# Optimization experiments

Measured on AMD Instinct MI355X. Metric: run time of the kernel, lower is better.

Reference implementation:

```python
"""Interleaved hybrid decoder trunk: 4 pre-RMSNorm residual layers cycling three causal token mixers.

Layer i uses token mixer (i mod 3) and is followed by a SwiGLU FFN:
  0: short gated convolution (LFM2-style)  y = W_out(B * conv3(C * h)), with [B|C|h] = x W_in
  1: Griffin recurrent block: GeLU gate branch * RG-LRU(conv4(x W_x)), associative scan over positions
  2: multi-head latent attention (DeepSeek-V3 style) with QK-norm and a shared decoupled rotary key
  3: short gated convolution (own parameters)
Inputs:  x (BATCH, SEQ, D_MODEL) float32, positions (BATCH, SEQ) int32, plus parameters
         stacked per mixer type (leading dim = number of layers using that mixer) or per layer.
Output:  residual stream (BATCH, SEQ, D_MODEL).
"""
import math
import jax, jax.numpy as jnp
from jax import lax

D_MODEL = 1024
BATCH = 8
SEQ = 4096
DEPTH = 4

N_MIXERS = 3
N_CONV_LAYERS = (DEPTH + 2) // 3
N_LRU_LAYERS = (DEPTH + 1) // 3
N_MLA_LAYERS = DEPTH // 3

CONV_WIDTH = 3

LRU_WIDTH = 1280
LRU_BLOCKS = 10
LRU_BLOCK_W = LRU_WIDTH // LRU_BLOCKS
LRU_CONV_WIDTH = 4
LRU_C = 8.0

MLA_HEADS = 8
Q_LORA_RANK = 384
KV_LORA_RANK = 256
QK_NOPE_DIM = 128
QK_ROPE_DIM = 64
V_HEAD_DIM = 128
ROPE_THETA = 10000.0
Q_BLOCK = 128

D_FF = ((8 * D_MODEL // 3 + 255) // 256) * 256

NORM_EPS = 1e-6


def rms_norm(x, g):
    xf = x.astype(jnp.float32)
    y = xf * lax.rsqrt(jnp.mean(xf * xf, axis=-1, keepdims=True) + NORM_EPS)
    return (y * g.astype(jnp.float32)).astype(x.dtype)


def causal_depthwise_conv(x, w):
    width, ch = w.shape
    return lax.conv_general_dilated(
        x, w[:, None, :].astype(x.dtype), window_strides=(1,),
        padding=[(width - 1, 0)], dimension_numbers=('NWC', 'WIO', 'NWC'),
        feature_group_count=ch)


def short_conv_mixer(xn, w_in, w_conv, w_out):
    b_gate, c_gate, h = jnp.split(xn @ w_in, 3, axis=-1)
    y = b_gate * causal_depthwise_conv(c_gate * h, w_conv)
    return y @ w_out


def rg_lru(xs, wa, ba, wx, bx, lam):
    bsz, seq, width = xs.shape
    xb = xs.reshape(bsz, seq, LRU_BLOCKS, LRU_BLOCK_W)
    r = jax.nn.sigmoid(jnp.einsum('bsnd,nde->bsne', xb, wa) + ba).reshape(bsz, seq, width)
    i = jax.nn.sigmoid(jnp.einsum('bsnd,nde->bsne', xb, wx) + bx).reshape(bsz, seq, width)
    log_a = LRU_C * r.astype(jnp.float32) * jax.nn.log_sigmoid(lam.astype(jnp.float32))
    a = jnp.exp(log_a)
    mult = jnp.sqrt(-jnp.expm1(2.0 * log_a))
    b = mult * (i * xs).astype(jnp.float32)

    def combine(left, right):
        a_l, b_l = left
        a_r, b_r = right
        return a_l * a_r, a_r * b_l + b_r

    _, h = lax.associative_scan(combine, (a, b), axis=1)
    return h.astype(xs.dtype)


def recurrent_mixer(xn, w_in, conv_w, conv_b, gate_a_w, gate_a_b, gate_x_w, gate_x_b, lam, w_out):
    gate_branch, rec_branch = jnp.split(xn @ w_in, 2, axis=-1)
    gate = jax.nn.gelu(gate_branch, approximate=True)
    rec = causal_depthwise_conv(rec_branch, conv_w) + conv_b
    h = rg_lru(rec, gate_a_w, gate_a_b, gate_x_w, gate_x_b, lam)
    return (gate * h) @ w_out


def apply_rope(t, cos, sin):
    half = t.shape[-1] // 2
    tf = t.astype(jnp.float32)
    t1, t2 = tf[..., :half], tf[..., half:]
    return jnp.concatenate([t1 * cos - t2 * sin, t2 * cos + t1 * sin], axis=-1).astype(t.dtype)


def mla_mixer(xn, cos, sin, w_down, q_norm, kv_norm, w_uq, w_ukv,
              qn_norm, qr_norm, kn_norm, kr_norm, w_o):
    bsz, seq, _ = xn.shape
    c = xn @ w_down
    c_q = c[..., :Q_LORA_RANK]
    c_kv = c[..., Q_LORA_RANK:Q_LORA_RANK + KV_LORA_RANK]
    k_rope = c[..., Q_LORA_RANK + KV_LORA_RANK:]

    q = (rms_norm(c_q, q_norm) @ w_uq).reshape(bsz, seq, MLA_HEADS, QK_NOPE_DIM + QK_ROPE_DIM)
    kv = (rms_norm(c_kv, kv_norm) @ w_ukv).reshape(bsz, seq, MLA_HEADS, QK_NOPE_DIM + V_HEAD_DIM)
    q_nope = rms_norm(q[..., :QK_NOPE_DIM], qn_norm)
    q_rope = apply_rope(rms_norm(q[..., QK_NOPE_DIM:], qr_norm), cos[:, :, None, :], sin[:, :, None, :])
    k_nope = rms_norm(kv[..., :QK_NOPE_DIM], kn_norm)
    v = kv[..., QK_NOPE_DIM:]
    k_rope = apply_rope(rms_norm(k_rope, kr_norm), cos, sin)

    scale = 1.0 / math.sqrt(QK_NOPE_DIM + QK_ROPE_DIM)
    n_blk = seq // Q_BLOCK

    def to_blocks(t):
        return t.reshape(bsz, n_blk, Q_BLOCK, *t.shape[2:]).transpose(1, 0, 2, 3, 4)

    k_idx = jnp.arange(seq)

    def attend(args):
        qn_b, qr_b, start = args
        s = (jnp.einsum('bqhd,bkhd->bhqk', qn_b, k_nope)
             + jnp.einsum('bqhr,bkr->bhqk', qr_b, k_rope)).astype(jnp.float32) * scale
        q_idx = start + jnp.arange(Q_BLOCK)
        mask = k_idx[None, :] <= q_idx[:, None]
        s = jnp.where(mask, s, jnp.finfo(jnp.float32).min)
        p = jax.nn.softmax(s, axis=-1).astype(v.dtype)
        return jnp.einsum('bhqk,bkhd->bqhd', p, v)

    starts = jnp.arange(n_blk, dtype=jnp.int32) * Q_BLOCK
    o = lax.map(attend, (to_blocks(q_nope), to_blocks(q_rope), starts))
    o = o.transpose(1, 0, 2, 3, 4).reshape(bsz, seq, MLA_HEADS * V_HEAD_DIM)
    return o @ w_o


def swiglu_ffn(xn, w_gu, w_down):
    gate, up = jnp.split(xn @ w_gu, 2, axis=-1)
    return (jax.nn.silu(gate) * up) @ w_down


def setup_inputs(seed: int = 0) -> dict:
    key = jax.random.key(seed)
    ks = iter(jax.random.split(key, 40))
    f32 = jnp.float32
    res = (2 * DEPTH) ** -0.5

    def nrm(shape, scale):
        return jax.random.normal(next(ks), shape, f32) * scale

    def gain(shape):
        return 1.0 + 0.05 * jax.random.normal(next(ks), shape, f32)

    x = jax.random.normal(next(ks), (BATCH, SEQ, D_MODEL), f32)
    offset = jax.random.randint(next(ks), (BATCH, 1), 0, 1024, dtype=jnp.int32)
    positions = offset + jnp.arange(SEQ, dtype=jnp.int32)[None, :]

    mix_norm = gain((DEPTH, D_MODEL))

    nA = N_CONV_LAYERS
    conv_w_in = nrm((nA, D_MODEL, 3 * D_MODEL), D_MODEL ** -0.5)
    conv_w = nrm((nA, CONV_WIDTH, D_MODEL), CONV_WIDTH ** -0.5)
    conv_w_out = nrm((nA, D_MODEL, D_MODEL), D_MODEL ** -0.5 * res)

    nB = N_LRU_LAYERS
    lru_w_in = nrm((nB, D_MODEL, 2 * LRU_WIDTH), D_MODEL ** -0.5)
    lru_conv_w = nrm((nB, LRU_CONV_WIDTH, LRU_WIDTH), LRU_CONV_WIDTH ** -0.5)
    lru_conv_b = nrm((nB, LRU_WIDTH), 0.01)
    lru_gate_a_w = nrm((nB, LRU_BLOCKS, LRU_BLOCK_W, LRU_BLOCK_W), LRU_BLOCK_W ** -0.5)
    lru_gate_a_b = nrm((nB, LRU_BLOCKS, LRU_BLOCK_W), 0.01)
    lru_gate_x_w = nrm((nB, LRU_BLOCKS, LRU_BLOCK_W, LRU_BLOCK_W), LRU_BLOCK_W ** -0.5)
    lru_gate_x_b = nrm((nB, LRU_BLOCKS, LRU_BLOCK_W), 0.01)
    a0 = jax.random.uniform(next(ks), (nB, LRU_WIDTH), f32, 0.9, 0.999)
    lru_lambda = jnp.log(a0) - jnp.log1p(-a0)
    lru_w_out = nrm((nB, LRU_WIDTH, D_MODEL), LRU_WIDTH ** -0.5 * res)

    nC = N_MLA_LAYERS
    mla_w_down = nrm((nC, D_MODEL, Q_LORA_RANK + KV_LORA_RANK + QK_ROPE_DIM), D_MODEL ** -0.5)
    mla_q_norm = gain((nC, Q_LORA_RANK))
    mla_kv_norm = gain((nC, KV_LORA_RANK))
    mla_w_uq = nrm((nC, Q_LORA_RANK, MLA_HEADS * (QK_NOPE_DIM + QK_ROPE_DIM)), Q_LORA_RANK ** -0.5)
    mla_w_ukv = nrm((nC, KV_LORA_RANK, MLA_HEADS * (QK_NOPE_DIM + V_HEAD_DIM)), KV_LORA_RANK ** -0.5)
    mla_qn_norm = gain((nC, QK_NOPE_DIM))
    mla_qr_norm = gain((nC, QK_ROPE_DIM))
    mla_kn_norm = gain((nC, QK_NOPE_DIM))
    mla_kr_norm = gain((nC, QK_ROPE_DIM))
    mla_w_o = nrm((nC, MLA_HEADS * V_HEAD_DIM, D_MODEL), (MLA_HEADS * V_HEAD_DIM) ** -0.5 * res)

    ffn_norm = gain((DEPTH, D_MODEL))
    ffn_w_gu = nrm((DEPTH, D_MODEL, 2 * D_FF), D_MODEL ** -0.5)
    ffn_w_down = nrm((DEPTH, D_FF, D_MODEL), D_FF ** -0.5 * res)

    return {'x': x, 'positions': positions, 'mix_norm': mix_norm,
            'conv_w_in': conv_w_in, 'conv_w': conv_w, 'conv_w_out': conv_w_out,
            'lru_w_in': lru_w_in, 'lru_conv_w': lru_conv_w, 'lru_conv_b': lru_conv_b,
            'lru_gate_a_w': lru_gate_a_w, 'lru_gate_a_b': lru_gate_a_b,
            'lru_gate_x_w': lru_gate_x_w, 'lru_gate_x_b': lru_gate_x_b,
            'lru_lambda': lru_lambda, 'lru_w_out': lru_w_out,
            'mla_w_down': mla_w_down, 'mla_q_norm': mla_q_norm, 'mla_kv_norm': mla_kv_norm,
            'mla_w_uq': mla_w_uq, 'mla_w_ukv': mla_w_ukv,
            'mla_qn_norm': mla_qn_norm, 'mla_qr_norm': mla_qr_norm,
            'mla_kn_norm': mla_kn_norm, 'mla_kr_norm': mla_kr_norm, 'mla_w_o': mla_w_o,
            'ffn_norm': ffn_norm, 'ffn_w_gu': ffn_w_gu, 'ffn_w_down': ffn_w_down}


def reference(x, positions, mix_norm, conv_w_in, conv_w, conv_w_out,
              lru_w_in, lru_conv_w, lru_conv_b, lru_gate_a_w, lru_gate_a_b,
              lru_gate_x_w, lru_gate_x_b, lru_lambda, lru_w_out,
              mla_w_down, mla_q_norm, mla_kv_norm, mla_w_uq, mla_w_ukv,
              mla_qn_norm, mla_qr_norm, mla_kn_norm, mla_kr_norm, mla_w_o,
              ffn_norm, ffn_w_gu, ffn_w_down):
    inv_freq = ROPE_THETA ** (-jnp.arange(0, QK_ROPE_DIM, 2, dtype=jnp.float32) / QK_ROPE_DIM)
    angle = positions.astype(jnp.float32)[..., None] * inv_freq
    cos, sin = jnp.cos(angle), jnp.sin(angle)

    h = x
    for i in range(DEPTH):
        kind, j = i % N_MIXERS, i // N_MIXERS
        xn = rms_norm(h, mix_norm[i])
        if kind == 0:
            y = short_conv_mixer(xn, conv_w_in[j], conv_w[j], conv_w_out[j])
        elif kind == 1:
            y = recurrent_mixer(xn, lru_w_in[j], lru_conv_w[j], lru_conv_b[j],
                                lru_gate_a_w[j], lru_gate_a_b[j], lru_gate_x_w[j],
                                lru_gate_x_b[j], lru_lambda[j], lru_w_out[j])
        else:
            y = mla_mixer(xn, cos, sin, mla_w_down[j], mla_q_norm[j], mla_kv_norm[j],
                          mla_w_uq[j], mla_w_ukv[j], mla_qn_norm[j], mla_qr_norm[j],
                          mla_kn_norm[j], mla_kr_norm[j], mla_w_o[j])
        h = h + y
        h = h + swiglu_ffn(rms_norm(h, ffn_norm[i]), ffn_w_gu[i], ffn_w_down[i])
    return h
```

## Files before the change

kernel.hip:

```cpp
#include <hip/hip_runtime.h>
#include <hip/hip_cooperative_groups.h>
#include <cstdio>
namespace cg = cooperative_groups;

#define LAS __attribute__((address_space(3)))
typedef unsigned short bf16_t;
typedef short bf16x8 __attribute__((ext_vector_type(8)));
typedef short s16x4 __attribute__((ext_vector_type(4)));
typedef float f32x2 __attribute__((ext_vector_type(2)));
typedef float f32x4 __attribute__((ext_vector_type(4)));
typedef float f32x16 __attribute__((ext_vector_type(16)));
typedef unsigned u32x2 __attribute__((ext_vector_type(2)));
typedef unsigned u32x4 __attribute__((ext_vector_type(4)));
typedef __bf16 bf2_t __attribute__((ext_vector_type(2)));

#define PROBE_MASK 0x0u
#define PROBE_SYNCS 0
#define PROBE_P0 0
constexpr int T = 32768, DM = 1024, SEQ = 4096, NBATCH = 8, DFF = 2816, LW = 1280;
constexpr int NTHREADS = 512;
constexpr float EPS = 1e-6f;
constexpr size_t MiB = 1ull << 20;
constexpr size_t OFF_WCIN = 0;
constexpr size_t OFF_WCOUT = 12 * MiB;
constexpr size_t OFF_WLIN = 16 * MiB;
constexpr size_t OFF_WLG = 21 * MiB;
constexpr size_t OFF_WLOUT = 22 * MiB + MiB / 4;
constexpr size_t OFF_WMD = 24 * MiB + 3 * MiB / 4;
constexpr size_t OFF_WUQ = 26 * MiB + MiB / 4;
constexpr size_t OFF_WUKV = 27 * MiB + 3 * MiB / 8;
constexpr size_t OFF_WO = 28 * MiB + 3 * MiB / 8;
constexpr size_t OFF_WGU = 31 * MiB;
constexpr size_t OFF_WDN = 75 * MiB;
constexpr size_t OFF_HB = 97 * MiB;
constexpr size_t OFF_SSQ = 161 * MiB;
constexpr size_t OFF_CL = OFF_SSQ + 11ull * T * 4;
constexpr size_t OFF_BAR = OFF_CL + 8192;
constexpr size_t OFF_R = 163 * MiB;
constexpr size_t OFF_ACT = OFF_R;
constexpr size_t OFF_U = OFF_R, OFF_BG = OFF_R + 64 * MiB, OFF_Y = OFF_R + 128 * MiB;
constexpr size_t OFF_GATE = OFF_R, OFF_RECB = OFF_R + 80 * MiB, OFF_XS = OFF_R + 160 * MiB, OFF_LA = OFF_R + 240 * MiB, OFF_CARRY = OFF_R + 320 * MiB;
constexpr size_t OFF_CBUF = OFF_R, OFF_OBUF = OFF_R, OFF_QB = OFF_R + 64 * MiB, OFF_KVB = OFF_R + 160 * MiB, OFF_KR = OFF_R + 288 * MiB;
constexpr size_t WS_NEED = OFF_R + 326 * MiB;

struct Params { const void* in[28]; float* out; unsigned char* ws; };
typedef const void* kptr_t;
typedef const __attribute__((address_space(4))) kptr_t* KA;
#define P_IN(i) (ka[(i)])
#define P_OUT ((float*)ka[28])
#define P_WS ((unsigned char*)ka[29])

__device__ __forceinline__ unsigned pk_bf16(float lo, float hi) { bf2_t v = __builtin_convertvector((f32x2){lo, hi}, bf2_t); return __builtin_bit_cast(unsigned, v); }
__device__ __forceinline__ float bf_lo(unsigned w) { return __uint_as_float(w << 16); }
__device__ __forceinline__ float bf_hi(unsigned w) { return __uint_as_float(w & 0xffff0000u); }
__device__ __forceinline__ float bf1(bf16_t b) { return __uint_as_float(((unsigned)b) << 16); }
__device__ __forceinline__ float wave_sum(float v) {
#pragma unroll
    for (int o = 32; o >= 1; o >>= 1) v += __shfl_xor(v, o);
    return v;
}
__device__ __forceinline__ int otid() { int t = threadIdx.x; asm volatile("" : "+v"(t)); return t; }
__device__ __forceinline__ int obid() { int t = blockIdx.x; asm volatile("" : "+s"(t)); return t; }
__device__ __forceinline__ int ogrid() { int t = gridDim.x; asm volatile("" : "+s"(t)); return t; }
__device__ __forceinline__ float fast_sigmoid(float x) { return __builtin_amdgcn_rcpf(1.0f + __expf(-x)); }

namespace pg8 {
constexpr int BM = 256, BK = 64, HALF = 128, HTB = HALF * BK * 2, STAGE_BYTES = 8 * HTB, NXCD = 8, WGM = 8;
__device__ __forceinline__ int lds_byte(int r, int c) { const int st = (r >> 4) * 2 + (c >> 5), rr = r & 15, cc = c & 31, ob = rr * 64 + cc * 2; return st * 1024 + (ob ^ (((ob >> 9) & 1) << 5)); }
__device__ __forceinline__ void stage_rc(int b, int& R, int& C) { const int st = b / 1024, sb = b % 1024, swz = sb ^ (((sb >> 9) & 1) << 5); R = (st >> 1) * 16 + swz / 64; C = (st & 1) * 32 + (swz % 64) / 2; }
__device__ __forceinline__ int perm32(int rho) { const int n = rho >> 4, i = rho & 15; return 8 * (i >> 2) + 4 * n + (i & 3); }
struct Unit { int pm, pn; };
struct Gemm { const bf16_t* A; const bf16_t* Bt; int M, N, K, lda, akoff; };
struct StaticOrder {
    int nM, nN, nwg, G, c;
    __device__ void init(int M, int N, int G_, int c_) { nM = M / BM; nN = N / BM; nwg = nM * nN; G = G_; c = c_; }
    __device__ bool next(int i, Unit& u) const {
        const long L = (long)i * G + c; if (L >= nwg) return false;
        int wgid = (int)L; { const int q = nwg / NXCD, r = nwg % NXCD, xcd = wgid % NXCD, off = wgid / NXCD; wgid = (xcd < r ? xcd * (q + 1) : r * (q + 1) + (xcd - r) * q) + off; }
        const int nig = WGM * nN, gid = wgid / nig, fm = gid * WGM, gsz = (nM - fm) < WGM ? (nM - fm) : WGM;
        u.pm = fm + ((wgid % nig) % gsz); u.pn = (wgid % nig) / gsz; return true;
    }
};

// ... 81 lines not shown
    PG8_WAIT_V(0);
    if (wr == 0) PG8_BAR;
    PG8_BAR;
#undef PG8_SA
#undef PG8_SB
#undef PG8_STAGE
#undef PG8_LDA
#undef PG8_LDB
#undef PG8_MMA
#undef PG8_WAIT_V
#undef PG8_WAIT_L
#undef PG8_BAR
#undef PG8_SCHED
}
}

struct EP {
    bf16_t* o0; bf16_t* o1; const void* q2; void* q3; void* q4; const void* q5;
    int ld0, ld1, split, mode, type; float inv_dim;
};
#define EP_RS(p) ((const float*)(p).q2)
#define EP_SSQ0(p) ((float*)(p).q3)
#define EP_SSQ1(p) ((float*)(p).q4)
#define EP_RESID(p) ((const float*)(p).q2)
#define EP_FOUT(p) ((float*)(p).q4)
#define EP_XS(p) ((const bf16_t*)(p).q2)
#define EP_BA(p) ((const float*)(p).q3)
#define EP_BX(p) ((const float*)(p).q4)
#define EP_CL(p) ((const float*)(p).q5)
__device__ __forceinline__ void load_rstd(const EP& p, int row0, float (&rstd)[2][4]) {
#pragma unroll
    for (int ai = 0; ai < 2; ++ai)
#pragma unroll
        for (int m = 0; m < 4; ++m) rstd[ai][m] = __builtin_amdgcn_rsqf(EP_RS(p)[row0 + ai * 128 + m * 16] * p.inv_dim + EPS);
}
__device__ __forceinline__ u32x4 pack8(const f32x4 a, const f32x4 b) { u32x4 w; w.x = pk_bf16(a[0], a[1]); w.y = pk_bf16(a[2], a[3]); w.z = pk_bf16(b[0], b[1]); w.w = pk_bf16(b[2], b[3]); return w; }

struct EpiAll {
    static constexpr bool PERM = true;
    EP p;
    __device__ __forceinline__ void operator()(const f32x4 (&acc)[2][2][4][2], const pg8::Unit& u, int wr, int wc, int fr, int fq) const {
        const int row0 = u.pm * 256 + wr * 64 + fr;
        if (p.type == 0) {
            float rstd[2][4]; load_rstd(p, row0, rstd);
            if (u.pn < p.split) {
                const int col = u.pn * 128 + wc * 32 + fq * 8;
#pragma unroll
// ... 40 lines not shown
                    for (int bj = 0; bj < 2; ++bj) {
                        f32x4 v0 = acc[ai][bj][m][0] * r, v1 = acc[ai][bj][m][1] * r;
                        if (gelu) {
#pragma unroll
                            for (int j = 0; j < 4; ++j) {
                                const float a = v0[j], b = v1[j];
                                v0[j] = a * fast_sigmoid(1.5957691216f * (a + 0.044715f * a * a * a));
                                v1[j] = b * fast_sigmoid(1.5957691216f * (b + 0.044715f * b * b * b));
                            }
                        }
                        sq[bj] = (v0[0] * v0[0] + v0[1] * v0[1]) + (v0[2] * v0[2] + v0[3] * v0[3]) + (v1[0] * v1[0] + v1[1] * v1[1]) + (v1[2] * v1[2] + v1[3] * v1[3]);
                        *(u32x4*)(ob + (size_t)row * ld + col + bj * 128) = pack8(v0, v1);
                    }
                    if (p.mode == 2) {
                        float s = (u.pn == 2) ? sq[0] : sq[0] + sq[1];
                        s += __shfl_xor(s, 16); s += __shfl_xor(s, 32);
                        if (fq == 0) atomicAdd((u.pn == 0 ? EP_SSQ0(p) : EP_SSQ1(p)) + row, s);
                    }
                }
        } else if (p.type == 2) {
            const int col0 = u.pn * 256 + wc * 32 + 8 * fq;
#pragma unroll
            for (int ai = 0; ai < 2; ++ai) {
                f32x4 rb[4][2][2];
#pragma unroll
                for (int m = 0; m < 4; ++m)
#pragma unroll
                    for (int bj = 0; bj < 2; ++bj) {
                        const float* rp = EP_RESID(p) + (size_t)(row0 + ai * 128 + m * 16) * DM + col0 + bj * 128;
                        rb[m][bj][0] = *(const f32x4*)rp; rb[m][bj][1] = *(const f32x4*)(rp + 4);
                    }
                asm volatile("" ::: "memory");
#pragma unroll
                for (int m = 0; m < 4; ++m) {
                    const int row = row0 + ai * 128 + m * 16; const size_t off = (size_t)row * DM + col0;
                    float s = 0.f;
#pragma unroll
                    for (int bj = 0; bj < 2; ++bj) {
                        const f32x4 o0 = rb[m][bj][0] + acc[ai][bj][m][0], o1 = rb[m][bj][1] + acc[ai][bj][m][1];
                        *(f32x4*)(EP_FOUT(p) + off + bj * 128) = o0; *(f32x4*)(EP_FOUT(p) + off + bj * 128 + 4) = o1;
                        *(u32x4*)(p.o0 + off + bj * 128) = pack8(o0, o1);
                        s += (o0[0] * o0[0] + o0[1] * o0[1]) + (o0[2] * o0[2] + o0[3] * o0[3]) + (o1[0] * o1[0] + o1[1] * o1[1]) + (o1[2] * o1[2] + o1[3] * o1[3]);
                    }
                    s += __shfl_xor(s, 16); s += __shfl_xor(s, 32);
                    if (fq == 0) atomicAdd(EP_SSQ0(p) + row, s);
                }
                asm volatile("" ::: "memory");
            }
        } else {
            const int col = u.pn * 128 + wc * 32 + fq * 8;
#pragma unroll
            for (int n = 0; n < 2; ++n) {
                const f32x4 ba = *(const f32x4*)(EP_BA(p) + col + 4 * n), bx = *(const f32x4*)(EP_BX(p) + col + 4 * n), cl = *(const f32x4*)(EP_CL(p) + col + 4 * n);
                u32x2 xw[2][4];
#pragma unroll
                for (int ai = 0; ai < 2; ++ai)
#pragma unroll
                    for (int m = 0; m < 4; ++m) xw[ai][m] = *(const u32x2*)(EP_XS(p) + (size_t)(row0 + ai * 128 + m * 16) * LW + col + 4 * n);
                asm volatile("" ::: "memory");
#pragma unroll
                for (int ai = 0; ai < 2; ++ai)
#pragma unroll
                    for (int m = 0; m < 4; ++m) {
                        const size_t off = (size_t)(row0 + ai * 128 + m * 16) * LW + col + 4 * n;
                        const float xv[4] = {bf_lo(xw[ai][m].x), bf_hi(xw[ai][m].x), bf_lo(xw[ai][m].y), bf_hi(xw[ai][m].y)};
                        f32x4 la, bb;
#pragma unroll
                        for (int j = 0; j < 4; ++j) {
// ... 24 lines not shown
    unsigned char* const ws = P_WS;
    const float* mixn = (const float*)P_IN(2); const float* ffnn = (const float*)P_IN(25);
        if (j < 2) { jb = Job{(const float*)P_IN(3) + (size_t)j * DM * 3072, DM, 3072, (bf16_t*)(ws + OFF_WCIN) + (size_t)j * 3072 * DM, 3072, mixn + (j == 0 ? 0 : 3) * DM, 2}; }
    else if (j < 4) { const int i = j - 2; jb = Job{(const float*)P_IN(5) + (size_t)i * DM * DM, DM, DM, (bf16_t*)(ws + OFF_WCOUT) + (size_t)i * DM * DM, DM, nullptr, 0}; }
    else if (j == 4) jb = Job{(const float*)P_IN(6), DM, 2 * LW, (bf16_t*)(ws + OFF_WLIN), 2 * LW, mixn + 1 * DM, 0};
    else if (j == 5) jb = Job{(const float*)P_IN(14), LW, DM, (bf16_t*)(ws + OFF_WLOUT), DM, nullptr, 0};
    else if (j == 6) jb = Job{(const float*)P_IN(15), DM, 704, (bf16_t*)(ws + OFF_WMD), 768, mixn + 2 * DM, 3};
    else if (j == 7) jb = Job{(const float*)P_IN(18), 384, 1536, (bf16_t*)(ws + OFF_WUQ), 1536, (const float*)P_IN(16), 0};
    else if (j == 8) jb = Job{(const float*)P_IN(19), 256, 2048, (bf16_t*)(ws + OFF_WUKV), 2048, (const float*)P_IN(17), 0};
    else if (j == 9) jb = Job{(const float*)P_IN(24), DM, DM, (bf16_t*)(ws + OFF_WO), DM, nullptr, 0};
    else if (j < 14) { const int i = j - 10; jb = Job{(const float*)P_IN(26) + (size_t)i * DM * 2 * DFF, DM, 2 * DFF, (bf16_t*)(ws + OFF_WGU) + (size_t)i * 2 * DFF * DM, 2 * DFF, ffnn + i * DM, 1}; }
    else { const int i = j - 14; jb = Job{(const float*)P_IN(27) + (size_t)i * DFF * DM, DFF, DM, (bf16_t*)(ws + OFF_WDN) + (size_t)i * DM * DFF, DM, nullptr, 0}; }
}
__device__ void phase0(KA ka, LAS unsigned char* lds) {
    unsigned char* const ws = P_WS;
    const int tid = otid(), G = ogrid(), bx = obid(), lane = tid & 63, wid = tid >> 6;
    { float* z = (float*)(ws + OFF_SSQ) + T; const int n = 10 * T; for (int i = bx * NTHREADS + tid; i < n; i += G * NTHREADS) z[i] = 0.f; }
    if (bx == 0) { unsigned* bw = (unsigned*)(ws + OFF_BAR); for (int i = tid; i < 3456; i += NTHREADS) bw[i] = 0u; }
    if (bx == 0) { const float* lam = (const float*)P_IN(13); float* cl = (float*)(ws + OFF_CL); for (int c = tid; c < LW; c += NTHREADS) cl[c] = -8.0f * 1.4426950408889634f * log1pf(expf(-lam[c])); }
    { bf16_t* wlg = (bf16_t*)(ws + OFF_WLG); const float* wa = (const float*)P_IN(9); const float* wx = (const float*)P_IN(11);
      for (int i = bx * NTHREADS + tid; i < 2560 * 256; i += G * NTHREADS) { const int k = i & 255, row = i >> 8, n = row >> 8, gsel = (row >> 7) & 1, e = row & 127;
          float v = 0.f; if ((k >> 7) == (n & 1)) v = (gsel ? wx : wa)[((size_t)n * 128 + (k & 127)) * 128 + e];
          wlg[i] = (bf16_t)(pk_bf16(v, 0.f) & 0xffffu); } }
    { const float* x = (const float*)P_IN(0); bf16_t* hb = (bf16_t*)(ws + OFF_HB); float* ssq = (float*)(ws + OFF_SSQ);
      for (int row = bx * 8 + wid; row < T; row += G * 8) { float s = 0.f;
#pragma unroll
          for (int i = 0; i < 4; ++i) { const f32x4 v = *(const f32x4*)(x + (size_t)row * DM + i * 256 + lane * 4); s += (v[0] * v[0] + v[1] * v[1]) + (v[2] * v[2] + v[3] * v[3]);
              u32x2 w; w.x = pk_bf16(v[0], v[1]); w.y = pk_bf16(v[2], v[3]); *(u32x2*)(hb + (size_t)row * DM + i * 256 + lane * 4) = w; }
          s = wave_sum(s); if (lane == 0) ssq[row] = s; } }
    LAS float* tile = (LAS float*)lds;
    for (int j = 0; j < 18; ++j) {
        Job jb; get_job(ka, j, jb);
        const int tk = jb.K / 64, tn = jb.ndst / 64, ntile = tk * tn;
        for (int t = bx; t < ntile; t += G) {
            const int k0 = (t % tk) * 64, n0 = (t / tk) * 64; const int sc = src_col(jb.perm, n0, jb.ldsrc);
            __syncthreads();
#pragma unroll
            for (int i = 0; i < 8; ++i) { const int k = i * 8 + (tid >> 6), n = tid & 63; tile[k * 65 + n] = sc >= 0 ? jb.src[(size_t)(k0 + k) * jb.ldsrc + sc + n] : 0.f; }
            __syncthreads();
            const int n = tid >> 3, kc = (tid & 7) * 8; float v[8];
#pragma unroll
            for (int i = 0; i < 8; ++i) v[i] = tile[(kc + i) * 65 + n] * (jb.gain ? jb.gain[k0 + kc + i] : 1.0f);
            u32x4 w; w.x = pk_bf16(v[0], v[1]); w.y = pk_bf16(v[2], v[3]); w.z = pk_bf16(v[4], v[5]); w.w = pk_bf16(v[6], v[7]);
            *(u32x4*)(jb.dst + (size_t)(n0 + n) * jb.K + k0 + kc) = w;
        }
    }
    __syncthreads();
}

__device__ void conv3_phase(KA ka, const float* cw) {
    unsigned char* const ws = P_WS;
    const bf16_t* U = (const bf16_t*)(ws + OFF_U); const bf16_t* BG = (const bf16_t*)(ws + OFF_BG); bf16_t* Y = (bf16_t*)(ws + OFF_Y);
    const int nitem = (T / 16) * 128;
    const int gstride = ogrid() * NTHREADS;
    for (int id = obid() * NTHREADS + otid(); id < nitem; id += gstride) {
        const int cgp = id & 127, rc = id >> 7, c0 = cgp * 8, t0 = rc * 16;
        float w0[8], w1[8], w2[8], um2[8], um1[8];
#pragma unroll
        for (int j = 0; j < 8; ++j) { w0[j] = cw[c0 + j]; w1[j] = cw[DM + c0 + j]; w2[j] = cw[2 * DM + c0 + j]; um2[j] = 0.f; um1[j] = 0.f; }
        if ((t0 & (SEQ - 1)) != 0) {
            const u32x4 a = *(const u32x4*)(U + (size_t)(t0 - 2) * DM + c0), b = *(const u32x4*)(U + (size_t)(t0 - 1) * DM + c0);
            um2[0] = bf_lo(a.x); um2[1] = bf_hi(a.x); um2[2] = bf_lo(a.y); um2[3] = bf_hi(a.y); um2[4] = bf_lo(a.z); um2[5] = bf_hi(a.z); um2[6] = bf_lo(a.w); um2[7] = bf_hi(a.w);
            um1[0] = bf_lo(b.x); um1[1] = bf_hi(b.x); um1[2] = bf_lo(b.y); um1[3] = bf_hi(b.y); um1[4] = bf_lo(b.z); um1[5] = bf_hi(b.z); um1[6] = bf_lo(b.w); um1[7] = bf_hi(b.w);
        }
#pragma unroll 4
        for (int r = 0; r < 16; ++r) {
// ... 22 lines not shown
        for (int j = 0; j < 8; ++j) { w0[j] = cw[c0 + j]; w1[j] = cw[LW + c0 + j]; w2[j] = cw[2 * LW + c0 + j]; w3[j] = cw[3 * LW + c0 + j]; bs[j] = cb[c0 + j]; x3[j] = 0.f; x2[j] = 0.f; x1[j] = 0.f; }
        if ((t0 & (SEQ - 1)) != 0) {
            const u32x4 a = *(const u32x4*)(R + (size_t)(t0 - 3) * LW + c0), b = *(const u32x4*)(R + (size_t)(t0 - 2) * LW + c0), c = *(const u32x4*)(R + (size_t)(t0 - 1) * LW + c0);
            x3[0] = bf_lo(a.x); x3[1] = bf_hi(a.x); x3[2] = bf_lo(a.y); x3[3] = bf_hi(a.y); x3[4] = bf_lo(a.z); x3[5] = bf_hi(a.z); x3[6] = bf_lo(a.w); x3[7] = bf_hi(a.w);
            x2[0] = bf_lo(b.x); x2[1] = bf_hi(b.x); x2[2] = bf_lo(b.y); x2[3] = bf_hi(b.y); x2[4] = bf_lo(b.z); x2[5] = bf_hi(b.z); x2[6] = bf_lo(b.w); x2[7] = bf_hi(b.w);
            x1[0] = bf_lo(c.x); x1[1] = bf_hi(c.x); x1[2] = bf_lo(c.y); x1[3] = bf_hi(c.y); x1[4] = bf_lo(c.z); x1[5] = bf_hi(c.z); x1[6] = bf_lo(c.w); x1[7] = bf_hi(c.w);
        }
#pragma unroll 4
        for (int r = 0; r < 16; ++r) {
            const size_t off = (size_t)(t0 + r) * LW + c0;
            const u32x4 a = *(const u32x4*)(R + off);
            const float xc[8] = {bf_lo(a.x), bf_hi(a.x), bf_lo(a.y), bf_hi(a.y), bf_lo(a.z), bf_hi(a.z), bf_lo(a.w), bf_hi(a.w)};
            float y[8];
#pragma unroll
            for (int j = 0; j < 8; ++j) { y[j] = bs[j] + w0[j] * x3[j] + w1[j] * x2[j] + w2[j] * x1[j] + w3[j] * xc[j]; x3[j] = x2[j]; x2[j] = x1[j]; x1[j] = xc[j]; }
            u32x4 w; w.x = pk_bf16(y[0], y[1]); w.y = pk_bf16(y[2], y[3]); w.z = pk_bf16(y[4], y[5]); w.w = pk_bf16(y[6], y[7]);
            *(u32x4*)(XS + off) = w;
        }
    }
}
__device__ __forceinline__ void unpack8(const u32x4 w, float (&v)[8]) { v[0] = bf_lo(w.x); v[1] = bf_hi(w.x); v[2] = bf_lo(w.y); v[3] = bf_hi(w.y); v[4] = bf_lo(w.z); v[5] = bf_hi(w.z); v[6] = bf_lo(w.w); v[7] = bf_hi(w.w); }
__device__ void scan1_phase(KA ka) {
    unsigned char* const ws = P_WS;
    const bf16_t* LA = (const bf16_t*)(ws + OFF_LA); const bf16_t* BB = (const bf16_t*)(ws + OFF_RECB);
    float* CA = (float*)(ws + OFF_CARRY); float* CH = CA + NBATCH * 64 * LW;
    const int nitem = NBATCH * 64 * 160;
    const int gstride = ogrid() * NTHREADS;
    for (int id = obid() * NTHREADS + otid(); id < nitem; id += gstride) {
        const int c8 = id % 160, bj = id / 160;
        const size_t base = (size_t)bj * 64 * LW + c8 * 8;
        float s[8], h[8];
#pragma unroll
        for (int k = 0; k < 8; ++k) { s[k] = 0.f; h[k] = 0.f; }
#pragma unroll 8
        for (int t = 0; t < 64; ++t) {
            float l[8], b[8]; unpack8(*(const u32x4*)(LA + base + (size_t)t * LW), l); unpack8(*(const u32x4*)(BB + base + (size_t)t * LW), b);
#pragma unroll
            for (int k = 0; k < 8; ++k) { s[k] += l[k]; h[k] = __builtin_amdgcn_exp2f(l[k]) * h[k] + b[k]; }
        }
        float* ca = CA + (size_t)bj * LW + c8 * 8; float* ch = CH + (size_t)bj * LW + c8 * 8;
        *(f32x4*)ca = (f32x4){s[0], s[1], s[2], s[3]}; *(f32x4*)(ca + 4) = (f32x4){s[4], s[5], s[6], s[7]};
        *(f32x4*)ch = (f32x4){h[0], h[1], h[2], h[3]}; *(f32x4*)(ch + 4) = (f32x4){h[4], h[5], h[6], h[7]};
    }
}
__device__ void scan2_phase(KA ka) {
    unsigned char* const ws = P_WS;
    const bf16_t* LA = (const bf16_t*)(ws + OFF_LA); const bf16_t* BB = (const bf16_t*)(ws + OFF_RECB); bf16_t* GT = (bf16_t*)(ws + OFF_GATE);
    const float* CA = (const float*)(ws + OFF_CARRY); const float* CH = CA + NBATCH * 64 * LW;
    const int nitem = NBATCH * 64 * 160;
    const int gstride = ogrid() * NTHREADS;
    for (int id = obid() * NTHREADS + otid(); id < nitem; id += gstride) {
        const int c8 = id % 160, bj = id / 160, j = bj & 63, b0 = bj - j;
        float h[8];
#pragma unroll
        for (int k = 0; k < 8; ++k) h[k] = 0.f;
        const float* ca = CA + (size_t)b0 * LW + c8 * 8; const float* ch = CH + (size_t)b0 * LW + c8 * 8;
#pragma unroll 8
        for (int jj = 0; jj < j; ++jj) {
            const f32x4 a0 = *(const f32x4*)(ca + (size_t)jj * LW), a1 = *(const f32x4*)(ca + (size_t)jj * LW + 4);
            const f32x4 h0 = *(const f32x4*)(ch + (size_t)jj * LW), h1 = *(const f32x4*)(ch + (size_t)jj * LW + 4);
#pragma unroll
            for (int k = 0; k < 4; ++k) { h[k] = __builtin_amdgcn_exp2f(a0[k]) * h[k] + h0[k]; h[4 + k] = __builtin_amdgcn_exp2f(a1[k]) * h[4 + k] + h1[k]; }
        }
        const size_t base = (size_t)bj * 64 * LW + c8 * 8;
#pragma unroll 8
        for (int t = 0; t < 64; ++t) {
            const size_t o = base + (size_t)t * LW;
            float l[8], b[8], g[8]; unpack8(*(const u32x4*)(LA + o), l); unpack8(*(const u32x4*)(BB + o), b); unpack8(*(const u32x4*)(GT + o), g);
#pragma unroll
            for (int k = 0; k < 8; ++k) { h[k] = __builtin_amdgcn_exp2f(l[k]) * h[k] + b[k]; g[k] *= h[k]; }
// ... 280 lines not shown
__global__ void __launch_bounds__(NTHREADS) mega_fwd(Params p) {
    extern __shared__ __attribute__((aligned(16))) unsigned char lds_raw[];
    LAS unsigned char* lds = (LAS unsigned char*)lds_raw;
    cg::grid_group grid = cg::this_grid();
    KA ka = (KA)__builtin_amdgcn_kernarg_segment_ptr();
    (void)p;
    volatile LAS unsigned* xst = (volatile LAS unsigned*)(lds + pg8::STAGE_BYTES);
    if (threadIdx.x < 4) xst[threadIdx.x] = 0u;
    __syncthreads();
    for (int i = 0; i < PROBE_P0; ++i) { phase0(ka, lds); grid.sync(); }
    phase0(ka, lds);
    grid.sync();
    (void)xcd_barrier_post((unsigned*)(P_WS + OFF_BAR), xst);
#define GRID_BAR() do { XcdBarrier xb_; xb_.bar = (unsigned*)(P_WS + OFF_BAR); xb_.x = xb_xcc_id(); xb_.st = (volatile LAS unsigned*)(lds + pg8::STAGE_BYTES); xcd_barrier(xb_); } while (0)
    for (int i = 0; i < PROBE_SYNCS; ++i) GRID_BAR();
    for (int st = 0, rep = 0; st < 26; ++st) {
        asm volatile("" : "+s"(ka));
        unsigned char* const ws = P_WS;
        float* const ssq = (float*)(ws + OFF_SSQ);
        bf16_t* const hb = (bf16_t*)(ws + OFF_HB);
        const int op = g_prog[st][0], L = g_prog[st][1], sync_after = g_prog[st][2];
        const int j = L / 3;
        int gt = GT_NONE; pg8::Gemm g{}; EP e{};
        const float* resid_in = (L == 0) ? (const float*)P_IN(0) : (const float*)P_OUT;
        switch (op) {
        case OP_CIN:
            gt = GT_PAIR; g = pg8::Gemm{hb, (const bf16_t*)(ws + OFF_WCIN) + (size_t)j * 3072 * DM, T, 3072, DM, DM, 0};
            e.o0 = (bf16_t*)(ws + OFF_U); e.ld0 = DM; e.o1 = (bf16_t*)(ws + OFF_BG); e.ld1 = DM; e.split = 8; e.mode = 1; e.q2 = ssq + (size_t)(2 * L) * T; e.inv_dim = 1.0f / DM; break;
        case OP_CONV3: conv3_phase(ka, (const float*)P_IN(4) + (size_t)j * 3 * DM); break;
        case OP_COUT:
            gt = GT_RESID; g = pg8::Gemm{(const bf16_t*)(ws + OFF_Y), (const bf16_t*)(ws + OFF_WCOUT) + (size_t)j * DM * DM, T, DM, DM, DM, 0};
            e.q2 = resid_in; e.q4 = P_OUT; e.o0 = hb; e.q3 = ssq + (size_t)(2 * L + 1) * T; break;
        case OP_GU:
            gt = GT_PAIR; g = pg8::Gemm{hb, (const bf16_t*)(ws + OFF_WGU) + (size_t)L * 2 * DFF * DM, T, 2 * DFF, DM, DM, 0};
            e.o0 = (bf16_t*)(ws + OFF_ACT); e.ld0 = DFF; e.split = 1 << 20; e.mode = 0; e.q2 = ssq + (size_t)(2 * L + 1) * T; e.inv_dim = 1.0f / DM; break;
        case OP_DOWN:
            gt = GT_RESID; g = pg8::Gemm{(const bf16_t*)(ws + OFF_ACT), (const bf16_t*)(ws + OFF_WDN) + (size_t)L * DM * DFF, T, DM, DFF, DFF, 0};
            e.q2 = P_OUT; e.q4 = P_OUT; e.o0 = hb; e.q3 = ssq + (size_t)(L < 3 ? 2 * L + 2 : 10) * T; break;
        case OP_LIN:
            gt = GT_STORE; g = pg8::Gemm{hb, (const bf16_t*)(ws + OFF_WLIN), T, 2 * LW, DM, DM, 0};
            e.o0 = (bf16_t*)(ws + OFF_GATE); e.ld0 = LW; e.o1 = (bf16_t*)(ws + OFF_RECB); e.ld1 = LW; e.split = 5; e.mode = 1; e.q2 = ssq + (size_t)(2 * L) * T; e.inv_dim = 1.0f / DM; break;
        case OP_CONV4: conv4_phase(ka); break;
        case OP_GATE:
            gt = GT_GATE; g = pg8::Gemm{(const bf16_t*)(ws + OFF_XS), (const bf16_t*)(ws + OFF_WLG), T, 2 * LW, 256, LW, 256};
            e.o0 = (bf16_t*)(ws + OFF_LA); e.o1 = (bf16_t*)(ws + OFF_RECB); e.q2 = (const bf16_t*)(ws + OFF_XS);
            e.q3 = (void*)P_IN(10); e.q4 = (void*)P_IN(12); e.q5 = (const float*)(ws + OFF_CL); break;
        case OP_SCAN1: scan1_phase(ka); break;
        case OP_SCAN2: scan2_phase(ka); break;
        case OP_LOUT:
            gt = GT_RESID; g = pg8::Gemm{(const bf16_t*)(ws + OFF_GATE), (const bf16_t*)(ws + OFF_WLOUT), T, DM, LW, LW, 0};
            e.q2 = resid_in; e.q4 = P_OUT; e.o0 = hb; e.q3 = ssq + (size_t)(2 * L + 1) * T; break;
        case OP_MDOWN:
            gt = GT_STORE; g = pg8::Gemm{hb, (const bf16_t*)(ws + OFF_WMD), T, 768, DM, DM, 0};
            e.o0 = (bf16_t*)(ws + OFF_CBUF); e.ld0 = 768; e.split = 1 << 20; e.mode = 2; e.q2 = ssq + (size_t)(2 * L) * T; e.inv_dim = 1.0f / DM;
            e.q3 = ssq + (size_t)8 * T; e.q4 = ssq + (size_t)9 * T; break;
        case OP_UQ:
            gt = GT_STORE; g = pg8::Gemm{(const bf16_t*)(ws + OFF_CBUF) + 256, (const bf16_t*)(ws + OFF_WUQ), T, 1536, 384, 768, 0};
            e.o0 = (bf16_t*)(ws + OFF_QB); e.ld0 = 1536; e.split = 1 << 20; e.mode = 0; e.q2 = ssq + (size_t)9 * T; e.inv_dim = 1.0f / 384.0f; break;
        case OP_UKV:
            gt = GT_STORE; g = pg8::Gemm{(const bf16_t*)(ws + OFF_CBUF), (const bf16_t*)(ws + OFF_WUKV), T, 2048, 256, 768, 0};
            e.o0 = (bf16_t*)(ws + OFF_KVB); e.ld0 = 2048; e.split = 1 << 20; e.mode = 0; e.q2 = ssq + (size_t)8 * T; e.inv_dim = 1.0f / 256.0f; break;
        case OP_PREP: prep_phase(ka); break;
        case OP_ATTN: attn_phase(ka, lds); break;
        case OP_WO:
            gt = GT_RESID; g = pg8::Gemm{(const bf16_t*)(ws + OFF_OBUF), (const bf16_t*)(ws + OFF_WO), T, DM, DM, DM, 0};
            e.q2 = resid_in; e.q4 = P_OUT; e.o0 = hb; e.q3 = ssq + (size_t)(2 * L + 1) * T; break;
        default: break;
        }
        if (gt == GT_RESID && ((PROBE_MASK >> op) & 1u) && rep == 0) {
            e.q4 = ws + OFF_R + 192 * MiB; e.o0 = (bf16_t*)(ws + OFF_R + 256 * MiB); e.q3 = ssq + (size_t)10 * T; }
        if (gt != GT_NONE) {
            pg8::StaticOrder S; S.init(g.M, g.N, ogrid(), obid());
            e.type = gt - 1;
            EpiAll E{e}; pg8::gemm_phase<EpiAll>(lds, g, S, E);
        }
        if (sync_after) GRID_BAR();
        if (((PROBE_MASK >> op) & 1u) && rep == 0) { if (!sync_after) GRID_BAR(); rep = 1; --st; } else rep = 0;
    }
}

constexpr int LDS_BYTES = pg8::STAGE_BYTES + 64;

extern "C" void kernel_launch(void* const* d_in, const int* in_sizes, int n_in, void* d_out, int out_size, void* d_ws, size_t ws_size, hipStream_t stream) {
    static int grid_blocks = 0;
    if (grid_blocks == 0) {
        if (n_in != 28 || ws_size < WS_NEED) { fprintf(stderr, "kernel_launch: unexpected inputs (n_in %d, ws %zu, need %zu)\n", n_in, ws_size, (size_t)WS_NEED); grid_blocks = -1; return; }
        int dev = 0, cus = 0, per_cu = 0;
        hipGetDevice(&dev);
        hipDeviceGetAttribute(&cus, hipDeviceAttributeMultiprocessorCount, dev);
        hipFuncSetAttribute((const void*)mega_fwd, hipFuncAttributeMaxDynamicSharedMemorySize, LDS_BYTES);
        hipOccupancyMaxActiveBlocksPerMultiprocessor(&per_cu, (const void*)mega_fwd, NTHREADS, LDS_BYTES);
        if (per_cu < 1) { fprintf(stderr, "kernel_launch: occupancy query returned %d\n", per_cu); per_cu = 1; }
        grid_blocks = cus;
// ... 11 lines not shown
```

Measured before the change: 4.584 ms.

## Store residual stream as bf16 plus extra mantissa byte instead of fp32

```diff
diff --git a/kernel.hip b/kernel.hip
--- a/kernel.hip
+++ b/kernel.hip
@@ -36,12 +36,13 @@
 constexpr size_t OFF_SSQ = 161 * MiB;
 constexpr size_t OFF_CL = OFF_SSQ + 11ull * T * 4;
 constexpr size_t OFF_BAR = OFF_CL + 8192;
-constexpr size_t OFF_R = 163 * MiB;
+constexpr size_t OFF_B3 = 163 * MiB;
+constexpr size_t OFF_R = 195 * MiB;
 constexpr size_t OFF_ACT = OFF_R;
 constexpr size_t OFF_U = OFF_R, OFF_BG = OFF_R + 64 * MiB, OFF_Y = OFF_R + 128 * MiB;
-constexpr size_t OFF_GATE = OFF_R, OFF_RECB = OFF_R + 80 * MiB, OFF_XS = OFF_R + 160 * MiB, OFF_LA = OFF_R + 240 * MiB, OFF_CARRY = OFF_R + 320 * MiB;
+constexpr size_t OFF_GATE = OFF_R, OFF_RECB = OFF_R + 80 * MiB, OFF_XS = OFF_R + 160 * MiB, OFF_CARRY = OFF_R + 240 * MiB;
 constexpr size_t OFF_CBUF = OFF_R, OFF_OBUF = OFF_R, OFF_QB = OFF_R + 64 * MiB, OFF_KVB = OFF_R + 160 * MiB, OFF_KR = OFF_R + 288 * MiB;
-constexpr size_t WS_NEED = OFF_R + 326 * MiB;
+constexpr size_t WS_NEED = OFF_R + 316 * MiB;
 
 struct Params { const void* in[28]; float* out; unsigned char* ws; };
 typedef const void* kptr_t;
@@ -59,6 +60,14 @@
     for (int o = 32; o >= 1; o >>= 1) v += __shfl_xor(v, o);
     return v;
 }
+__device__ __forceinline__ float res_dec(unsigned hb16, unsigned b3) { return __uint_as_float(((hb16 - (b3 >> 7)) << 16) | (b3 << 8) | 0x80u); }
+__device__ __forceinline__ void res_dec8(const u32x4 h, const u32x2 b, float (&v)[8]) {
+    v[0] = res_dec(h.x & 0xffffu, b.x & 0xffu); v[1] = res_dec(h.x >> 16, (b.x >> 8) & 0xffu); v[2] = res_dec(h.y & 0xffffu, (b.x >> 16) & 0xffu); v[3] = res_dec(h.y >> 16, b.x >> 24);
+    v[4] = res_dec(h.z & 0xffffu, b.y & 0xffu); v[5] = res_dec(h.z >> 16, (b.y >> 8) & 0xffu); v[6] = res_dec(h.w & 0xffffu, (b.y >> 16) & 0xffu); v[7] = res_dec(h.w >> 16, b.y >> 24);
+}
+__device__ __forceinline__ unsigned res_hb2(float a, float b) { return ((__float_as_uint(a) + 0x8000u) >> 16) | ((__float_as_uint(b) + 0x8000u) & 0xffff0000u); }
+__device__ __forceinline__ unsigned res_b4(float a, float b, float c, float d) {
+    return ((__float_as_uint(a) >> 8) & 0xffu) | (__float_as_uint(b) & 0xff00u) | ((__float_as_uint(c) << 8) & 0xff0000u) | ((__float_as_uint(d) << 16) & 0xff000000u); }
 __device__ __forceinline__ int otid() { int t = threadIdx.x; asm volatile("" : "+v"(t)); return t; }
 __device__ __forceinline__ int obid() { int t = blockIdx.x; asm volatile("" : "+s"(t)); return t; }
 __device__ __forceinline__ int ogrid() { int t = gridDim.x; asm volatile("" : "+s"(t)); return t; }
@@ -186,7 +195,7 @@
 #define EP_RS(p) ((const float*)(p).q2)
 #define EP_SSQ0(p) ((float*)(p).q3)
 #define EP_SSQ1(p) ((float*)(p).q4)
-#define EP_RESID(p) ((const float*)(p).q2)
+#define EP_B3(p) ((unsigned char*)(p).q2)
 #define EP_FOUT(p) ((float*)(p).q4)
 #define EP_XS(p) ((const bf16_t*)(p).q2)
 #define EP_BA(p) ((const float*)(p).q3)
@@ -273,13 +282,13 @@
             const int col0 = u.pn * 256 + wc * 32 + 8 * fq;
 #pragma unroll
             for (int ai = 0; ai < 2; ++ai) {
-                f32x4 rb[4][2][2];
+                u32x4 rh[4][2]; u32x2 rb[4][2];
 #pragma unroll
                 for (int m = 0; m < 4; ++m)
 #pragma unroll
                     for (int bj = 0; bj < 2; ++bj) {
-                        const float* rp = EP_RESID(p) + (size_t)(row0 + ai * 128 + m * 16) * DM + col0 + bj * 128;
-                        rb[m][bj][0] = *(const f32x4*)rp; rb[m][bj][1] = *(const f32x4*)(rp + 4);
+                        const size_t off = (size_t)(row0 + ai * 128 + m * 16) * DM + col0 + bj * 128;
+                        rh[m][bj] = *(const u32x4*)(p.o0 + off); rb[m][bj] = *(const u32x2*)(EP_B3(p) + off);
                     }
                 asm volatile("" ::: "memory");
 #pragma unroll
@@ -288,13 +297,22 @@
                     float s = 0.f;
 #pragma unroll
                     for (int bj = 0; bj < 2; ++bj) {
-                        const f32x4 o0 = rb[m][bj][0] + acc[ai][bj][m][0], o1 = rb[m][bj][1] + acc[ai][bj][m][1];
-                        *(f32x4*)(EP_FOUT(p) + off + bj * 128) = o0; *(f32x4*)(EP_FOUT(p) + off + bj * 128 + 4) = o1;
-                        *(u32x4*)(p.o0 + off + bj * 128) = pack8(o0, o1);
-                        s += (o0[0] * o0[0] + o0[1] * o0[1]) + (o0[2] * o0[2] + o0[3] * o0[3]) + (o1[0] * o1[0] + o1[1] * o1[1]) + (o1[2] * o1[2] + o1[3] * o1[3]);
-                    }
-                    s += __shfl_xor(s, 16); s += __shfl_xor(s, 32);
-                    if (fq == 0) atomicAdd(EP_SSQ0(p) + row, s);
+                        float o[8]; res_dec8(rh[m][bj], rb[m][bj], o);
+#pragma unroll
+                        for (int j = 0; j < 4; ++j) { o[j] += acc[ai][bj][m][0][j]; o[4 + j] += acc[ai][bj][m][1][j]; }
+                        if (p.mode == 1) {
+                            *(f32x4*)(EP_FOUT(p) + off + bj * 128) = (f32x4){o[0], o[1], o[2], o[3]}; *(f32x4*)(EP_FOUT(p) + off + bj * 128 + 4) = (f32x4){o[4], o[5], o[6], o[7]};
+                        } else {
+                            u32x4 hw; hw.x = res_hb2(o[0], o[1]); hw.y = res_hb2(o[2], o[3]); hw.z = res_hb2(o[4], o[5]); hw.w = res_hb2(o[6], o[7]);
+                            u32x2 bw; bw.x = res_b4(o[0], o[1], o[2], o[3]); bw.y = res_b4(o[4], o[5], o[6], o[7]);
+                            *(u32x4*)(p.o0 + off + bj * 128) = hw; *(u32x2*)(EP_B3(p) + off + bj * 128) = bw;
+                            s += (o[0] * o[0] + o[1] * o[1]) + (o[2] * o[2] + o[3] * o[3]) + (o[4] * o[4] + o[5] * o[5]) + (o[6] * o[6] + o[7] * o[7]);
+                        }
+                    }
+                    if (p.mode != 1) {
+                        s += __shfl_xor(s, 16); s += __shfl_xor(s, 32);
+                        if (fq == 0) atomicAdd(EP_SSQ0(p) + row, s);
+                    }
                 }
                 asm volatile("" ::: "memory");
             }
@@ -365,26 +383,36 @@
       for (int i = bx * NTHREADS + tid; i < 2560 * 256; i += G * NTHREADS) { const int k = i & 255, row = i >> 8, n = row >> 8, gsel = (row >> 7) & 1, e = row & 127;
           float v = 0.f; if ((k >> 7) == (n & 1)) v = (gsel ? wx : wa)[((size_t)n * 128 + (k & 127)) * 128 + e];
           wlg[i] = (bf16_t)(pk_bf16(v, 0.f) & 0xffffu); } }
-    { const float* x = (const float*)P_IN(0); bf16_t* hb = (bf16_t*)(ws + OFF_HB); float* ssq = (float*)(ws + OFF_SSQ);
+    { const float* x = (const float*)P_IN(0); bf16_t* hb = (bf16_t*)(ws + OFF_HB); unsigned char* b3 = ws + OFF_B3; float* ssq = (float*)(ws + OFF_SSQ);
       for (int row = bx * 8 + wid; row < T; row += G * 8) { float s = 0.f;
 #pragma unroll
-          for (int i = 0; i < 4; ++i) { const f32x4 v = *(const f32x4*)(x + (size_t)row * DM + i * 256 + lane * 4); s += (v[0] * v[0] + v[1] * v[1]) + (v[2] * v[2] + v[3] * v[3]);
-              u32x2 w; w.x = pk_bf16(v[0], v[1]); w.y = pk_bf16(v[2], v[3]); *(u32x2*)(hb + (size_t)row * DM + i * 256 + lane * 4) = w; }
+          for (int i = 0; i < 4; ++i) { const size_t o = (size_t)row * DM + i * 256 + lane * 4; const f32x4 v = *(const f32x4*)(x + o); s += (v[0] * v[0] + v[1] * v[1]) + (v[2] * v[2] + v[3] * v[3]);
+              u32x2 w; w.x = res_hb2(v[0], v[1]); w.y = res_hb2(v[2], v[3]); *(u32x2*)(hb + o) = w; *(unsigned*)(b3 + o) = res_b4(v[0], v[1], v[2], v[3]); }
           s = wave_sum(s); if (lane == 0) ssq[row] = s; } }
     LAS float* tile = (LAS float*)lds;
-    for (int j = 0; j < 18; ++j) {
+    int jstart[19]; { int acc_ = 0;
+#pragma unroll
+        for (int j = 0; j < 18; ++j) { Job jb; get_job(ka, j, jb); jstart[j] = acc_; acc_ += (jb.K / 64) * (jb.ndst / 256); } jstart[18] = acc_; }
+    for (int t = bx; t < jstart[18]; t += G) {
+        int j = 0;
+#pragma unroll
+        for (int q = 1; q < 18; ++q) j += (t >= jstart[q]) ? 1 : 0;
         Job jb; get_job(ka, j, jb);
-        const int tk = jb.K / 64, tn = jb.ndst / 64, ntile = tk * tn;
-        for (int t = bx; t < ntile; t += G) {
-            const int k0 = (t % tk) * 64, n0 = (t / tk) * 64; const int sc = src_col(jb.perm, n0, jb.ldsrc);
-            __syncthreads();
-#pragma unroll
-            for (int i = 0; i < 8; ++i) { const int k = i * 8 + (tid >> 6), n = tid & 63; tile[k * 65 + n] = sc >= 0 ? jb.src[(size_t)(k0 + k) * jb.ldsrc + sc + n] : 0.f; }
-            __syncthreads();
-            const int n = tid >> 3, kc = (tid & 7) * 8; float v[8];
-#pragma unroll
-            for (int i = 0; i < 8; ++i) v[i] = tile[(kc + i) * 65 + n] * (jb.gain ? jb.gain[k0 + kc + i] : 1.0f);
-            u32x4 w; w.x = pk_bf16(v[0], v[1]); w.y = pk_bf16(v[2], v[3]); w.z = pk_bf16(v[4], v[5]); w.w = pk_bf16(v[6], v[7]);
+        const int tl = t - jstart[j], tk = jb.K / 64, k0 = (tl % tk) * 64, n0 = (tl / tk) * 256;
+        const int sc = src_col(jb.perm, n0 + (lane >> 4) * 64, jb.ldsrc);
+        f32x4 v[8];
+#pragma unroll
+        for (int i = 0; i < 8; ++i) v[i] = sc >= 0 ? *(const f32x4*)(jb.src + (size_t)(k0 + wid * 8 + i) * jb.ldsrc + sc + (lane & 15) * 4) : (f32x4){0.f, 0.f, 0.f, 0.f};
+        __syncthreads();
+#pragma unroll
+        for (int i = 0; i < 8; ++i) *(LAS f32x4*)(tile + (wid * 8 + i) * 260 + lane * 4) = v[i];
+        __syncthreads();
+#pragma unroll
+        for (int r = 0; r < 4; ++r) {
+            const int item = tid + 512 * r, n = item & 255, kc = (item >> 8) * 8; float x[8];
+#pragma unroll
+            for (int i = 0; i < 8; ++i) x[i] = tile[(kc + i) * 260 + n] * (jb.gain ? jb.gain[k0 + kc + i] : 1.0f);
+            u32x4 w; w.x = pk_bf16(x[0], x[1]); w.y = pk_bf16(x[2], x[3]); w.z = pk_bf16(x[4], x[5]); w.w = pk_bf16(x[6], x[7]);
             *(u32x4*)(jb.dst + (size_t)(n0 + n) * jb.K + k0 + kc) = w;
         }
     }
@@ -453,7 +481,7 @@
 __device__ __forceinline__ void unpack8(const u32x4 w, float (&v)[8]) { v[0] = bf_lo(w.x); v[1] = bf_hi(w.x); v[2] = bf_lo(w.y); v[3] = bf_hi(w.y); v[4] = bf_lo(w.z); v[5] = bf_hi(w.z); v[6] = bf_lo(w.w); v[7] = bf_hi(w.w); }
 __device__ void scan1_phase(KA ka) {
     unsigned char* const ws = P_WS;
-    const bf16_t* LA = (const bf16_t*)(ws + OFF_LA); const bf16_t* BB = (const bf16_t*)(ws + OFF_RECB);
+    const bf16_t* LA = (const bf16_t*)P_OUT; const bf16_t* BB = (const bf16_t*)(ws + OFF_RECB);
     float* CA = (float*)(ws + OFF_CARRY); float* CH = CA + NBATCH * 64 * LW;
     const int nitem = NBATCH * 64 * 160;
     const int gstride = ogrid() * NTHREADS;
@@ -476,7 +504,7 @@
 }
 __device__ void scan2_phase(KA ka) {
     unsigned char* const ws = P_WS;
-    const bf16_t* LA = (const bf16_t*)(ws + OFF_LA); const bf16_t* BB = (const bf16_t*)(ws + OFF_RECB); bf16_t* GT = (bf16_t*)(ws + OFF_GATE);
+    const bf16_t* LA = (const bf16_t*)P_OUT; const bf16_t* BB = (const bf16_t*)(ws + OFF_RECB); bf16_t* GT = (bf16_t*)(ws + OFF_GATE);
     const float* CA = (const float*)(ws + OFF_CARRY); const float* CH = CA + NBATCH * 64 * LW;
     const int nitem = NBATCH * 64 * 160;
     const int gstride = ogrid() * NTHREADS;
@@ -803,7 +831,6 @@
         const int op = g_prog[st][0], L = g_prog[st][1], sync_after = g_prog[st][2];
         const int j = L / 3;
         int gt = GT_NONE; pg8::Gemm g{}; EP e{};
-        const float* resid_in = (L == 0) ? (const float*)P_IN(0) : (const float*)P_OUT;
         switch (op) {
         case OP_CIN:
             gt = GT_PAIR; g = pg8::Gemm{hb, (const bf16_t*)(ws + OFF_WCIN) + (size_t)j * 3072 * DM, T, 3072, DM, DM, 0};
@@ -811,26 +838,26 @@
         case OP_CONV3: conv3_phase(ka, (const float*)P_IN(4) + (size_t)j * 3 * DM); break;
         case OP_COUT:
             gt = GT_RESID; g = pg8::Gemm{(const bf16_t*)(ws + OFF_Y), (const bf16_t*)(ws + OFF_WCOUT) + (size_t)j * DM * DM, T, DM, DM, DM, 0};
-            e.q2 = resid_in; e.q4 = P_OUT; e.o0 = hb; e.q3 = ssq + (size_t)(2 * L + 1) * T; break;
+            e.q2 = ws + OFF_B3; e.o0 = hb; e.q3 = ssq + (size_t)(2 * L + 1) * T; break;
         case OP_GU:
             gt = GT_PAIR; g = pg8::Gemm{hb, (const bf16_t*)(ws + OFF_WGU) + (size_t)L * 2 * DFF * DM, T, 2 * DFF, DM, DM, 0};
             e.o0 = (bf16_t*)(ws + OFF_ACT); e.ld0 = DFF; e.split = 1 << 20; e.mode = 0; e.q2 = ssq + (size_t)(2 * L + 1) * T; e.inv_dim = 1.0f / DM; break;
         case OP_DOWN:
             gt = GT_RESID; g = pg8::Gemm{(const bf16_t*)(ws + OFF_ACT), (const bf16_t*)(ws + OFF_WDN) + (size_t)L * DM * DFF, T, DM, DFF, DFF, 0};
-            e.q2 = P_OUT; e.q4 = P_OUT; e.o0 = hb; e.q3 = ssq + (size_t)(L < 3 ? 2 * L + 2 : 10) * T; break;
+            e.q2 = ws + OFF_B3; e.q4 = P_OUT; e.mode = (L == 3) ? 1 : 0; e.o0 = hb; e.q3 = ssq + (size_t)(L < 3 ? 2 * L + 2 : 10) * T; break;
         case OP_LIN:
             gt = GT_STORE; g = pg8::Gemm{hb, (const bf16_t*)(ws + OFF_WLIN), T, 2 * LW, DM, DM, 0};
             e.o0 = (bf16_t*)(ws + OFF_GATE); e.ld0 = LW; e.o1 = (bf16_t*)(ws + OFF_RECB); e.ld1 = LW; e.split = 5; e.mode = 1; e.q2 = ssq + (size_t)(2 * L) * T; e.inv_dim = 1.0f / DM; break;
         case OP_CONV4: conv4_phase(ka); break;
         case OP_GATE:
             gt = GT_GATE; g = pg8::Gemm{(const bf16_t*)(ws + OFF_XS), (const bf16_t*)(ws + OFF_WLG), T, 2 * LW, 256, LW, 256};
-            e.o0 = (bf16_t*)(ws + OFF_LA); e.o1 = (bf16_t*)(ws + OFF_RECB); e.q2 = (const bf16_t*)(ws + OFF_XS);
+            e.o0 = (bf16_t*)P_OUT; e.o1 = (bf16_t*)(ws + OFF_RECB); e.q2 = (const bf16_t*)(ws + OFF_XS);
             e.q3 = (void*)P_IN(10); e.q4 = (void*)P_IN(12); e.q5 = (const float*)(ws + OFF_CL); break;
         case OP_SCAN1: scan1_phase(ka); break;
         case OP_SCAN2: scan2_phase(ka); break;
         case OP_LOUT:
             gt = GT_RESID; g = pg8::Gemm{(const bf16_t*)(ws + OFF_GATE), (const bf16_t*)(ws + OFF_WLOUT), T, DM, LW, LW, 0};
-            e.q2 = resid_in; e.q4 = P_OUT; e.o0 = hb; e.q3 = ssq + (size_t)(2 * L + 1) * T; break;
+            e.q2 = ws + OFF_B3; e.o0 = hb; e.q3 = ssq + (size_t)(2 * L + 1) * T; break;
         case OP_MDOWN:
             gt = GT_STORE; g = pg8::Gemm{hb, (const bf16_t*)(ws + OFF_WMD), T, 768, DM, DM, 0};
             e.o0 = (bf16_t*)(ws + OFF_CBUF); e.ld0 = 768; e.split = 1 << 20; e.mode = 2; e.q2 = ssq + (size_t)(2 * L) * T; e.inv_dim = 1.0f / DM;
@@ -845,11 +872,11 @@
         case OP_ATTN: attn_phase(ka, lds); break;
         case OP_WO:
             gt = GT_RESID; g = pg8::Gemm{(const bf16_t*)(ws + OFF_OBUF), (const bf16_t*)(ws + OFF_WO), T, DM, DM, DM, 0};
-            e.q2 = resid_in; e.q4 = P_OUT; e.o0 = hb; e.q3 = ssq + (size_t)(2 * L + 1) * T; break;
+            e.q2 = ws + OFF_B3; e.o0 = hb; e.q3 = ssq + (size_t)(2 * L + 1) * T; break;
         default: break;
         }
         if (gt == GT_RESID && ((PROBE_MASK >> op) & 1u) && rep == 0) {
-            e.q4 = ws + OFF_R + 192 * MiB; e.o0 = (bf16_t*)(ws + OFF_R + 256 * MiB); e.q3 = ssq + (size_t)10 * T; }
+            e.mode = 1; e.q4 = ws + OFF_R + 192 * MiB; }
         if (gt != GT_NONE) {
             pg8::StaticOrder S; S.init(g.M, g.N, ogrid(), obid());
             e.type = gt - 1;
```

After: 4.474 ms. 2.4% less time.
